# Optimization experiments

Measured on AMD Instinct MI355X. Metric: run time of the kernel, lower is better.

## Reference

```python
"""One inference step of a hybrid diffusion / flow-matching backbone (2 layers), shared weights.

Layer pattern (DEPTH layers, single mixer sub-layer each, adaLN-modulated pre-RMSNorm, gated residual):
  even layers: [multi-scale pooling mixer A (4 channel groups, windows 2/4/8/16) || 2-D neighbourhood
               attention B (8 heads, 8x16 clamped grid window + learned 2-D relative bias, plus all
               context keys in one softmax)], one combined input projection, one output projection.
  odd layers:  [short gated conv mixer C (width-3 depthwise) || Conformer conv module D (GLU, width-31
               depthwise, LayerNorm, swish)], one combined input projection, one output projection.
  Every branch carries a SiLU gate path of its own width (Mamba-block widening) instead of an FFN.
  Context tokens are an un-noised prefix: same weights, modulated by c_ctx, read only context tokens.

Inputs:
  x_prompt (BATCH, SEQ, D_MODEL)            context tokens of new requests (group i)
  x_sample (DEC_BATCH, DEC_SEQ, D_MODEL)    noisy latent tokens on a (DEC_SEQ//GRID_W, GRID_W) grid (group ii)
  cache_k, cache_v (DEC_BATCH, N_EVEN, N_HEADS_B, PAST_LEN, HEAD_DIM_B)  cached context keys/values
  c (DEC_BATCH, D_MODEL) conditioning vectors; c_ctx (D_MODEL,) learned context modulation vector
  followed by the weights.
Outputs (tuple):
  y_prompt  (BATCH, SEQ, D_MODEL)
  y_sample  (DEC_BATCH, DEC_SEQ, D_MODEL)
  new_cache_k (BATCH, N_EVEN, N_HEADS_B, SEQ, HEAD_DIM_B)
  new_cache_v (BATCH, N_EVEN, N_HEADS_B, SEQ, HEAD_DIM_B)
"""
import jax, jax.numpy as jnp
from jax import lax

D_MODEL = 1024
BATCH = 16
SEQ = 256
DEPTH = 2
DEC_BATCH = 2
DEC_SEQ = 1024
PAST_LEN = 256

GRID_W = 64
W_A = D_MODEL // 2
N_POOL_GROUPS = 4
POOL_GROUP = W_A // N_POOL_GROUPS
POOL_HALF = (1, 2, 4, 8)
N_HEADS_B = 8
HEAD_DIM_B = (D_MODEL // 2) // N_HEADS_B
W_B = N_HEADS_B * HEAD_DIM_B
WIN_H = 8
WIN_W = 16
W_C = D_MODEL // 2
W_D = D_MODEL // 2
CONV_C = 3
CONV_D = 31
N_EVEN = (DEPTH + 1) // 2
N_ODD = DEPTH // 2
IN_EVEN = 2 * W_A + 4 * W_B
IN_ODD = 4 * W_C + 3 * W_D
EPS = 1e-6


def rmsnorm(x, g):
    xf = x.astype(jnp.float32)
    y = xf * lax.rsqrt(jnp.mean(xf * xf, axis=-1, keepdims=True) + EPS)
    return (y * g.astype(jnp.float32)).astype(x.dtype)


def layernorm(x, g, b):
    xf = x.astype(jnp.float32)
    mu = jnp.mean(xf, axis=-1, keepdims=True)
    var = jnp.mean(jnp.square(xf - mu), axis=-1, keepdims=True)
    y = (xf - mu) * lax.rsqrt(var + EPS)
    return (y * g.astype(jnp.float32) + b.astype(jnp.float32)).astype(x.dtype)


def modulated_norm(x, cond, norm_g, w_mod, b_mod):
    m = jax.nn.silu(cond) @ w_mod + b_mod
    shift, scale, gate = jnp.split(m, 3, axis=-1)
    return rmsnorm(x, norm_g) * (1 + scale) + shift, gate


def depthwise_conv(x, w, width):
    return lax.conv_general_dilated(x, w[:, None, :], window_strides=(1,),
                                    padding=[(width // 2, width // 2)],
                                    dimension_numbers=('NWC', 'WIO', 'NWC'),
                                    feature_group_count=x.shape[-1])


def pool_mixer(u, w_pool, pool_scale):
    bsz, t, _ = u.shape
    uf = u.astype(jnp.float32).reshape(bsz, t, N_POOL_GROUPS, POOL_GROUP)
    cs = jnp.concatenate([jnp.zeros((bsz, 1, N_POOL_GROUPS, POOL_GROUP), jnp.float32),
                          jnp.cumsum(uf, axis=1)], axis=1)
    pos = jnp.arange(t)[:, None]
    half = jnp.array(POOL_HALF, dtype=jnp.int32)[None, :]
    lo = jnp.clip(pos - half, 0, t)
    hi = jnp.clip(pos + half, 0, t)
    gidx = jnp.arange(N_POOL_GROUPS)[None, :]
    win_sum = cs[:, hi, gidx] - cs[:, lo, gidx]
    mean = win_sum / (hi - lo).astype(jnp.float32)[None, :, :, None]
    p = (mean - uf).astype(u.dtype)
    y = jnp.einsum('btgc,gcd->btgd', p, w_pool).reshape(bsz, t, W_A)
    return y * pool_scale


def context_attention(q, k, v):
    bsz, l = q.shape[:2]
    s = jnp.einsum('bqhd,bkhd->bhqk', q, k).astype(jnp.float32) * (HEAD_DIM_B ** -0.5)
    p = jax.nn.softmax(s, axis=-1).astype(v.dtype)
    return jnp.einsum('bhqk,bkhd->bqhd', p, v).reshape(bsz, l, W_B)


def neighbourhood_attention(q, k, v, kc, vc, rpb):
    bsz, t = q.shape[:2]
    rows = t // GRID_W
    kh = min(WIN_H, rows)
    kw = min(WIN_W, GRID_W)
    qg = q.reshape(bsz, rows, GRID_W, N_HEADS_B, HEAD_DIM_B)
    kg = k.reshape(bsz, rows, GRID_W, N_HEADS_B, HEAD_DIM_B)
    vg = v.reshape(bsz, rows, GRID_W, N_HEADS_B, HEAD_DIM_B)
    r = jnp.arange(rows)
    row_idx = jnp.clip(r - kh // 2, 0, rows - kh)[:, None] + jnp.arange(kh)[None, :]
    k_band = kg[:, row_idx]
    v_band = vg[:, row_idx]
    col = jnp.arange(GRID_W)
    col_start = jnp.clip(col - kw // 2, 0, GRID_W - kw)
    col_ok = (col[None, :] >= col_start[:, None]) & (col[None, :] < col_start[:, None] + kw)
    dr = row_idx - r[:, None] + (WIN_H - 1)
    dc = jnp.clip(col[None, :] - col[:, None], -(WIN_W - 1), WIN_W - 1) + (WIN_W - 1)
    bias = rpb[:, dr[:, None, :, None], dc[None, :, None, :]].astype(jnp.float32)
    scale = HEAD_DIM_B ** -0.5
    s_loc = jnp.einsum('brqhd,brkwhd->bhrqkw', qg, k_band).astype(jnp.float32) * scale + bias
    s_loc = jnp.where(col_ok[:, None, :], s_loc, -jnp.inf)
    s_ctx = jnp.einsum('brqhd,bhld->bhrql', qg, kc).astype(jnp.float32) * scale
    n_loc = kh * GRID_W
    s = jnp.concatenate([s_loc.reshape(bsz, N_HEADS_B, rows, GRID_W, n_loc), s_ctx], axis=-1)
    p = jax.nn.softmax(s, axis=-1).astype(v.dtype)
    p_loc = p[..., :n_loc].reshape(bsz, N_HEADS_B, rows, GRID_W, kh, GRID_W)
    p_ctx = p[..., n_loc:]
    o = (jnp.einsum('bhrqkw,brkwhd->brqhd', p_loc, v_band)
         + jnp.einsum('bhrql,bhld->brqhd', p_ctx, vc))
    return o.reshape(bsz, t, W_B)


def even_layer(x, cond, ctx_kv, norm_g, w_mod, b_mod, w_in, w_pool, pool_scale, rpb, w_out):
    bsz, t, _ = x.shape
    h, gate = modulated_norm(x, cond, norm_g, w_mod, b_mod)
    proj = h @ w_in
    u_a, g_a, q, k, v, g_b = jnp.split(
        proj, [W_A, 2 * W_A, 2 * W_A + W_B, 2 * W_A + 2 * W_B, 2 * W_A + 3 * W_B], axis=-1)
    q = q.reshape(bsz, t, N_HEADS_B, HEAD_DIM_B)
    k = k.reshape(bsz, t, N_HEADS_B, HEAD_DIM_B)
    v = v.reshape(bsz, t, N_HEADS_B, HEAD_DIM_B)
    a_out = pool_mixer(u_a, w_pool, pool_scale) * jax.nn.silu(g_a)
    if ctx_kv is None:
        att = context_attention(q, k, v)
        kv = (k.transpose(0, 2, 1, 3), v.transpose(0, 2, 1, 3))
    else:
        att = neighbourhood_attention(q, k, v, ctx_kv[0], ctx_kv[1], rpb)
        kv = None
    b_out = att * jax.nn.silu(g_b)
    y = jnp.concatenate([a_out, b_out], axis=-1) @ w_out
    return x + gate * y, kv


def odd_layer(x, cond, norm_g, w_mod, b_mod, w_in, conv_c, conv_d, conv_d_b, ln_g, ln_b, w_out):
    h, gate = modulated_norm(x, cond, norm_g, w_mod, b_mod)
    proj = h @ w_in
    b_c, c_c, x_c, g_c, a_d, b_d, g_d = jnp.split(
        proj, [W_C, 2 * W_C, 3 * W_C, 4 * W_C, 4 * W_C + W_D, 4 * W_C + 2 * W_D], axis=-1)
    c_out = b_c * depthwise_conv(c_c * x_c, conv_c, CONV_C) * jax.nn.silu(g_c)
    z = depthwise_conv(a_d * jax.nn.sigmoid(b_d), conv_d, CONV_D) + conv_d_b
    z = jax.nn.silu(layernorm(z, ln_g, ln_b))
    d_out = z * jax.nn.silu(g_d)
    y = jnp.concatenate([c_out, d_out], axis=-1) @ w_out
    return x + gate * y


def setup_inputs(seed: int = 0) -> dict:
    key = jax.random.key(seed)
    ks = jax.random.split(key, 24)
    nrm = lambda k, s: jax.random.normal(k, s, jnp.float32)
    D = D_MODEL
    return {
        "x_prompt": nrm(ks[0], (BATCH, SEQ, D)),
        "x_sample": nrm(ks[1], (DEC_BATCH, DEC_SEQ, D)),
        "cache_k": nrm(ks[2], (DEC_BATCH, N_EVEN, N_HEADS_B, PAST_LEN, HEAD_DIM_B)),
        "cache_v": nrm(ks[3], (DEC_BATCH, N_EVEN, N_HEADS_B, PAST_LEN, HEAD_DIM_B)),
        "c": nrm(ks[4], (DEC_BATCH, D)),
        "c_ctx": nrm(ks[5], (D,)),
        "norm_g": 1.0 + 0.02 * nrm(ks[6], (DEPTH, D)),
        "w_mod": 0.5 * D ** -0.5 * nrm(ks[7], (DEPTH, D, 3 * D)),
        "b_mod": 0.02 * nrm(ks[8], (DEPTH, 3 * D)),
        "w_in_even": D ** -0.5 * nrm(ks[9], (N_EVEN, D, IN_EVEN)),
        "w_pool": POOL_GROUP ** -0.5 * nrm(ks[10], (N_EVEN, N_POOL_GROUPS, POOL_GROUP, POOL_GROUP)),
        "pool_scale": 1.0 + 0.1 * nrm(ks[11], (N_EVEN, W_A)),
        "rpb": 0.1 * nrm(ks[12], (N_EVEN, N_HEADS_B, 2 * WIN_H - 1, 2 * WIN_W - 1)),
        "w_out_even": (W_A + W_B) ** -0.5 * nrm(ks[13], (N_EVEN, W_A + W_B, D)),
        "w_in_odd": D ** -0.5 * nrm(ks[14], (N_ODD, D, IN_ODD)),
        "conv_c": CONV_C ** -0.5 * nrm(ks[15], (N_ODD, CONV_C, W_C)),
        "conv_d": CONV_D ** -0.5 * nrm(ks[16], (N_ODD, CONV_D, W_D)),
        "conv_d_b": 0.02 * nrm(ks[17], (N_ODD, W_D)),
        "ln_g": 1.0 + 0.02 * nrm(ks[18], (N_ODD, W_D)),
        "ln_b": 0.02 * nrm(ks[19], (N_ODD, W_D)),
        "w_out_odd": (W_C + W_D) ** -0.5 * nrm(ks[20], (N_ODD, W_C + W_D, D)),
        "final_g": 1.0 + 0.02 * nrm(ks[21], (D,)),
    }


def reference(x_prompt, x_sample, cache_k, cache_v, c, c_ctx, norm_g, w_mod, b_mod,
              w_in_even, w_pool, pool_scale, rpb, w_out_even, w_in_odd, conv_c, conv_d,
              conv_d_b, ln_g, ln_b, w_out_odd, final_g):
    cond_ctx = c_ctx[None, None, :]
    cond_lat = c[:, None, :]
    xp, xs = x_prompt, x_sample
    new_k, new_v = [], []
    for layer in range(DEPTH):
        i = layer // 2
        common = (norm_g[layer], w_mod[layer], b_mod[layer])
        if layer % 2 == 0:
            ew = (w_in_even[i], w_pool[i], pool_scale[i], rpb[i], w_out_even[i])
            xp, kv = even_layer(xp, cond_ctx, None, *common, *ew)
            new_k.append(kv[0])
            new_v.append(kv[1])
            xs, _ = even_layer(xs, cond_lat, (cache_k[:, i], cache_v[:, i]), *common, *ew)
        else:
            ow = (w_in_odd[i], conv_c[i], conv_d[i], conv_d_b[i], ln_g[i], ln_b[i], w_out_odd[i])
            xp = odd_layer(xp, cond_ctx, *common, *ow)
            xs = odd_layer(xs, cond_lat, *common, *ow)
    y_prompt = rmsnorm(xp, final_g)
    y_sample = rmsnorm(xs, final_g)
    new_cache_k = jnp.stack(new_k, axis=1)
    new_cache_v = jnp.stack(new_v, axis=1)
    return (y_prompt, y_sample, new_cache_k, new_cache_v)
```

## Files before the change

kernel.hip:

```cpp
#include <hip/hip_runtime.h>
#include <hip/hip_cooperative_groups.h>
#include <cstdio>
namespace cg = cooperative_groups;

#define PROBE_REPEAT 0x00
#define PROBE_SYNC2 0
#ifndef MULTI_LAUNCH
#define MULTI_LAUNCH 0
#endif

typedef unsigned short u16;
using bf16x8 = __attribute__((ext_vector_type(8))) short;
using f32x4 = __attribute__((ext_vector_type(4))) float;
using u32x4 = __attribute__((ext_vector_type(4))) unsigned;
using u32x2 = __attribute__((ext_vector_type(2))) unsigned;

constexpr int D = 1024;
constexpr int NP = 4096;
constexpr int NS = 2048;
constexpr int NTOK = NP + NS;
constexpr int IN_E = 3072;
constexpr int IN_O = 3584;
constexpr int NTHR = 256;
constexpr int SMEM_BYTES = 64 * 1024;

struct P {
  const float *x_prompt, *x_sample, *cache_k, *cache_v, *c, *c_ctx, *norm_g, *w_mod, *b_mod, *w_in_even, *w_pool,
      *pool_scale, *rpb, *w_out_even, *w_in_odd, *conv_c, *conv_d, *conv_d_b, *ln_g, *ln_b, *w_out_odd, *final_g;
  float* out;
  float* mod;
  u16 *wt_in_even, *wt_out_even, *wt_in_odd, *wt_out_odd, *wpt;
  u16 *h, *proj, *cat;
  u16 *kcb, *vcb;
  float *rowss;
  float *bias1;
  float* x1;
  unsigned* bar;
  unsigned long long use_cg;
};

typedef __bf16 hbf2 __attribute__((ext_vector_type(2)));
typedef float hf2 __attribute__((ext_vector_type(2)));
__device__ __forceinline__ unsigned pack2(float a, float b) {
  const hf2 v = {a, b};
  return __builtin_bit_cast(unsigned, __builtin_convertvector(v, hbf2));
}
__device__ __forceinline__ u16 f2bf(float f) { return (u16)(pack2(f, 0.f) & 0xffffu); }
__device__ __forceinline__ float bf2f(u16 h) { return __uint_as_float(((unsigned)h) << 16); }
using nf4 = __attribute__((ext_vector_type(4))) float;
__device__ __forceinline__ float4 ld_nt(const float* p) {
  const nf4 v = __builtin_nontemporal_load(reinterpret_cast<const nf4*>(p));
  return make_float4(v.x, v.y, v.z, v.w);
}
__device__ __forceinline__ void st_nt(float* p, float4 v) {
  nf4 q; q.x = v.x; q.y = v.y; q.z = v.z; q.w = v.w;
  __builtin_nontemporal_store(q, reinterpret_cast<nf4*>(p));
}
__device__ __forceinline__ float bflo(unsigned u) { return __uint_as_float(u << 16); }
__device__ __forceinline__ float bfhi(unsigned u) { return __uint_as_float(u & 0xffff0000u); }
__device__ __forceinline__ float silu_f(float x) { return x * __builtin_amdgcn_rcpf(1.f + __expf(-x)); }
__device__ __forceinline__ float sigmoid_f(float x) { return __builtin_amdgcn_rcpf(1.f + __expf(-x)); }
__device__ __forceinline__ float wave_sum(float v) {
#pragma unroll
  for (int o = 32; o >= 1; o >>= 1) v += __shfl_xor(v, o);
  return v;
}
__device__ __forceinline__ int cond_of_token(int tok) { return tok < NP ? 0 : 1 + ((tok - NP) >> 10); }

__device__ void mod_unit(const P& p, int u, float* sm) {
  const int layer = u / 96, cg32 = u % 96;
  const int tid = threadIdx.x;
  float* sc = sm;
  float* red = sm + 3 * 1024;
  __syncthreads();
#pragma unroll
  for (int q = 0; q < 12; ++q) {
    const int i = tid + q * NTHR;
    const int cv = i >> 10, k = i & 1023;
    const float v = (cv == 0) ? p.c_ctx[k] : p.c[(cv - 1) * 1024 + k];
    sc[i] = silu_f(v);
  }
  __syncthreads();
  const int cq = tid & 7, ks = tid >> 3;
  const float* W = p.w_mod + (size_t)layer * 1024 * 3072 + cg32 * 32 + cq * 4;
  float a[3][4] = {};
#pragma unroll 8
  for (int i = 0; i < 32; ++i) {
    int k = ks * 32 + i;
    const nf4 wq = __builtin_nontemporal_load(reinterpret_cast<const nf4*>(W + (size_t)k * 3072));
    float4 w = make_float4(wq.x, wq.y, wq.z, wq.w);
#pragma unroll
    for (int cv = 0; cv < 3; ++cv) {
      float s = sc[cv * 1024 + k];
      a[cv][0] += s * w.x; a[cv][1] += s * w.y; a[cv][2] += s * w.z; a[cv][3] += s * w.w;
    }
  }
#pragma unroll
  for (int cv = 0; cv < 3; ++cv)
#pragma unroll
    for (int j = 0; j < 4; ++j) {
      float v = a[cv][j];
      v += __shfl_xor(v, 8); v += __shfl_xor(v, 16); v += __shfl_xor(v, 32);
      a[cv][j] = v;
    }
  const int lane = tid & 63, wid = tid >> 6;
  if (lane < 8) {
#pragma unroll
    for (int cv = 0; cv < 3; ++cv)
#pragma unroll
      for (int j = 0; j < 4; ++j) red[wid * 96 + cv * 32 + lane * 4 + j] = a[cv][j];
  }
  __syncthreads();
  if (tid < 96) {
    int cv = tid >> 5, col = tid & 31;
    float v = red[tid] + red[96 + tid] + red[192 + tid] + red[288 + tid];
    int n = cg32 * 32 + col;
    v += p.b_mod[layer * 3072 + n];
    p.mod[(layer * 3 + cv) * 3072 + n] = v;
  }
}

__device__ __forceinline__ int perm_row_general(int s) {
  const int tile = s >> 7, c = s & 127, wc = c >> 6, q = c & 63;
  const int n = ((q >> 5) << 1) | ((q >> 2) & 1), i = (((q >> 3) & 3) << 2) | (q & 3);
  return tile * 128 + wc * 64 + n * 16 + i;
}
__device__ __forceinline__ int perm_row_odd(int s) {
  if (s >= 3072) return perm_row_general(s);
  const int region = s >> 9, ch = s & 511;
  const int type = (region == 0 || region == 3) ? 0 : (region <= 2 ? 1 : 2);
  const int member = (region == 0 || region == 1 || region == 4) ? 0 : 1;
  const int chunk = ch >> 6, wc = (ch >> 5) & 1, cw = ch & 31;
  const int n = member * 2 + ((cw >> 2) & 1), i = ((cw >> 3) << 2) | (cw & 3);
  return (type * 8 + chunk) * 128 + wc * 64 + n * 16 + i;
}
template <int MODE>
__device__ void transpose_tile(const float* __restrict__ src, u16* __restrict__ dst, int K, int N, int t, float* sm) {
  const int tid = threadIdx.x;
  const int ntn = N >> 6;
  const int k0 = (t / ntn) * 64, n0 = (t % ntn) * 64;
  __syncthreads();
  {
    const int r = tid >> 4, c4 = tid & 15;
#pragma unroll
    for (int i = 0; i < 4; ++i) {
      int k = r + 16 * i;
      const nf4 vq = __builtin_nontemporal_load(reinterpret_cast<const nf4*>(src + (size_t)(k0 + k) * N + n0 + c4 * 4));
      float4 v = make_float4(vq.x, vq.y, vq.z, vq.w);
      float* d = sm + k * 65 + c4 * 4;
      d[0] = v.x; d[1] = v.y; d[2] = v.z; d[3] = v.w;
    }
  }
  __syncthreads();
  {
    const int kc = tid & 7, nl = tid >> 3;
#pragma unroll
    for (int i = 0; i < 2; ++i) {
      int n = nl + 32 * i;
      float v[8];
#pragma unroll
      for (int j = 0; j < 8; ++j) v[j] = sm[(kc * 8 + j) * 65 + n];
      u32x4 o;
      o.x = pack2(v[0], v[1]); o.y = pack2(v[2], v[3]); o.z = pack2(v[4], v[5]); o.w = pack2(v[6], v[7]);
      const int drow = MODE == 0 ? (n0 + n) : (MODE == 1 ? perm_row_general(n0 + n) : perm_row_odd(n0 + n));
      *reinterpret_cast<u32x4*>(dst + (size_t)drow * K + k0 + kc * 8) = o;
    }
  }
}

__device__ void phase0(const P& p, char* smem) {
  float* sm = reinterpret_cast<float*>(smem);
  constexpr int T0 = 192, T1 = T0 + 768, T2 = T1 + 256, T3 = T2 + 896, T4 = T3 + 256, T5 = T4 + 16;
  for (int u = blockIdx.x; u < T5; u += gridDim.x) {
    if (u < T0) mod_unit(p, u, sm);
    else if (u < T1) transpose_tile<1>(p.w_in_even, p.wt_in_even, 1024, 3072, u - T0, sm);
    else if (u < T2) transpose_tile<1>(p.w_out_even, p.wt_out_even, 1024, 1024, u - T1, sm);
    else if (u < T3) transpose_tile<2>(p.w_in_odd, p.wt_in_odd, 1024, 3584, u - T2, sm);
    else if (u < T4) transpose_tile<1>(p.w_out_odd, p.wt_out_odd, 1024, 1024, u - T3, sm);
    else { int t = u - T4; int g = t >> 2; transpose_tile<0>(p.w_pool + g * 16384, p.wpt + g * 16384, 128, 128, t & 3, sm); }
  }
}

__device__ void phase_norm(const P& p, int layer, const float* xa, const float* xb) {
  const int lane = threadIdx.x & 63, wid = threadIdx.x >> 6;
  if (layer == 0) {
    for (int prow = blockIdx.x * 4 + wid; prow < IN_O; prow += gridDim.x * 4) {
      const u16* wrow = p.wt_in_odd + (size_t)prow * D + lane * 16;
      const u32x4 w0 = *reinterpret_cast<const u32x4*>(wrow), w1 = *reinterpret_cast<const u32x4*>(wrow + 8);
      const float wf[16] = {bflo(w0.x), bfhi(w0.x), bflo(w0.y), bfhi(w0.y), bflo(w0.z), bfhi(w0.z), bflo(w0.w), bfhi(w0.w),
                            bflo(w1.x), bfhi(w1.x), bflo(w1.y), bfhi(w1.y), bflo(w1.z), bfhi(w1.z), bflo(w1.w), bfhi(w1.w)};
#pragma unroll
      for (int cv = 0; cv < 3; ++cv) {
        const float* sh = p.mod + (size_t)(3 + cv) * 3072 + lane * 16;
        float a = 0.f;
#pragma unroll
        for (int q = 0; q < 4; ++q) {
          const float4 s4 = *reinterpret_cast<const float4*>(sh + q * 4);
          a += s4.x * wf[q * 4] + s4.y * wf[q * 4 + 1] + s4.z * wf[q * 4 + 2] + s4.w * wf[q * 4 + 3];
        }
        a = wave_sum(a);
        if (lane == 0) p.bias1[cv * IN_O + prow] = a;
      }
    }
    for (int i = blockIdx.x * NTHR + threadIdx.x; i < 2 * 32768; i += gridDim.x * NTHR) {
      const float* src = (i < 32768 ? p.cache_k : p.cache_v) + (size_t)(i & 32767) * 8;
      u16* dst = (i < 32768 ? p.kcb : p.vcb) + (size_t)(i & 32767) * 8;
      const float4 a = ld_nt(src), c = ld_nt(src + 4);
      u32x4 o; o.x = pack2(a.x, a.y); o.y = pack2(a.z, a.w); o.z = pack2(c.x, c.y); o.w = pack2(c.z, c.w);
      *reinterpret_cast<u32x4*>(dst) = o;
    }
  }
  const float* g = p.norm_g + layer * 1024;
  for (int tok = blockIdx.x * 4 + wid; tok < NTOK; tok += gridDim.x * 4) {
    const float* x = tok < NP ? xa + (size_t)tok * D : xb + (size_t)(tok - NP) * D;
    const float* m = p.mod + (size_t)(layer * 3 + cond_of_token(tok)) * 3072;
    float4 v[4], ggv[4], shv[4], scv[4];
    float ss = 0.f;
#pragma unroll
    for (int i = 0; i < 4; ++i) {
      const int k = i * 256 + lane * 4;
      v[i] = *reinterpret_cast<const float4*>(x + k);
      ggv[i] = *reinterpret_cast<const float4*>(g + k);
      shv[i] = *reinterpret_cast<const float4*>(m + k);
      scv[i] = *reinterpret_cast<const float4*>(m + 1024 + k);
    }
#pragma unroll
    for (int i = 0; i < 4; ++i) ss += v[i].x * v[i].x + v[i].y * v[i].y + v[i].z * v[i].z + v[i].w * v[i].w;
    ss = wave_sum(ss);
    const float rinv = rsqrtf(ss * (1.f / 1024.f) + 1e-6f);
#pragma unroll
    for (int i = 0; i < 4; ++i) {
      const int k = i * 256 + lane * 4;
      const float4 gg = ggv[i], sh = shv[i], sc = scv[i];
      float h0 = v[i].x * rinv * gg.x * (1.f + sc.x) + sh.x;
      float h1 = v[i].y * rinv * gg.y * (1.f + sc.y) + sh.y;
      float h2 = v[i].z * rinv * gg.z * (1.f + sc.z) + sh.z;
      float h3 = v[i].w * rinv * gg.w * (1.f + sc.w) + sh.w;
      u32x2 o; o.x = pack2(h0, h1); o.y = pack2(h2, h3);
      *reinterpret_cast<u32x2*>(p.h + (size_t)tok * D + k) = o;
    }
  }
}

template <int EPI, int BM>
__device__ void gemm_phase(const P& p, const u16* __restrict__ A, const u16* __restrict__ Bt, int N, char* smem) {
  constexpr int K = 1024, BK = 64;
  const int tid = threadIdx.x, wid = tid >> 6, lane = tid & 63, wr = wid >> 1, wc = wid & 1, fr = lane & 15, fq = lane >> 4;
  const int NT = N >> 7;
  constexpr int MI = BM / 32;
  constexpr int NAL = BM / 32;
  const int ntiles = (NTOK / BM) * NT;
  const int srow = tid >> 3;
  const int schunk = (tid & 7) ^ ((tid >> 4) & 7);
  const u16* ga = nullptr; const u16* gb = nullptr;
  if ((int)blockIdx.x < ntiles) {
    const int mt0 = blockIdx.x / NT, nt0 = blockIdx.x % NT;
    ga = A + (size_t)(mt0 * BM + srow) * K + schunk * 8;
    gb = Bt + (size_t)(nt0 * 128 + srow) * K + schunk * 8;
    __syncthreads();
#pragma unroll
// ... 26 lines not shown
          const int mtn = tn / NT, ntn = tn % NT;
          ga = A + (size_t)(mtn * BM + srow) * K + schunk * 8;
          gb = Bt + (size_t)(ntn * 128 + srow) * K + schunk * 8;
#pragma unroll
          for (int i = 0; i < NAL; ++i)
            __builtin_amdgcn_global_load_lds((const unsigned*)(ga + (size_t)(32 * i) * K), (unsigned*)(smem + i * 4096 + tid * 16), 16, 0, 0);
#pragma unroll
          for (int i = 0; i < 4; ++i)
            __builtin_amdgcn_global_load_lds((const unsigned*)(gb + (size_t)(32 * i) * K), (unsigned*)(smem + 16384 + i * 4096 + tid * 16), 16, 0, 0);
        }
      }
#pragma unroll
      for (int kk = 0; kk < 2; ++kk) {
        bf16x8 af[MI], bfr[4];
#pragma unroll
        for (int m = 0; m < MI; ++m) {
          const int r = wr * (BM / 2) + m * 16 + fr;
          af[m] = *reinterpret_cast<const bf16x8*>(SA + r * 128 + (((kk * 4 + fq) ^ ((r >> 1) & 7)) << 4));
        }
#pragma unroll
        for (int n = 0; n < 4; ++n) {
          const int r = wc * 64 + n * 16 + fr;
          bfr[n] = *reinterpret_cast<const bf16x8*>(SB + r * 128 + (((kk * 4 + fq) ^ ((r >> 1) & 7)) << 4));
        }
#pragma unroll
        for (int m = 0; m < MI; ++m)
#pragma unroll
          for (int n = 0; n < 4; ++n) acc[m][n] = __builtin_amdgcn_mfma_f32_16x16x32_bf16(bfr[n], af[m], acc[m][n], 0, 0, 0);
      }
    }
    if (EPI == 0) {
      const bool gate_tile = (nt >= 4 && nt < 8) || nt >= 20;
#pragma unroll
      for (int m = 0; m < MI; ++m) {
        const int row = brow + wr * (BM / 2) + m * 16 + fr;
#pragma unroll
        for (int np = 0; np < 2; ++np) {
          const int col = bcol + wc * 64 + np * 32 + fq * 8;
          float v[8];
#pragma unroll
          for (int j = 0; j < 4; ++j) { v[j] = acc[m][np * 2][j]; v[4 + j] = acc[m][np * 2 + 1][j]; }
          if (gate_tile) {
#pragma unroll
            for (int j = 0; j < 8; ++j) v[j] = silu_f(v[j]);
          }
          u32x4 o; o.x = pack2(v[0], v[1]); o.y = pack2(v[2], v[3]); o.z = pack2(v[4], v[5]); o.w = pack2(v[6], v[7]);
          *reinterpret_cast<u32x4*>(p.proj + (size_t)row * IN_E + col) = o;
          if (brow < NP && nt >= 12 && nt < 20) {
            const bool isv = nt >= 16;
            float* dst = p.out + (size_t)NTOK * D + (isv ? (size_t)16 * 8 * 256 * 64 : 0);
            const int cc = col - (isv ? 2048 : 1536);
            const int b = row >> 8, tt = row & 255, hh = cc >> 6, dd = cc & 63;
            float* d2 = dst + (((size_t)b * 8 + hh) * 256 + tt) * 64 + dd;
            st_nt(d2, make_float4(v[0], v[1], v[2], v[3]));
            st_nt(d2 + 4, make_float4(v[4], v[5], v[6], v[7]));
          }
        }
      }
    } else if (EPI == 2) {
      {
        const int cv = cond_of_token(brow);
        float rinv[MI];
#pragma unroll
        for (int m = 0; m < MI; ++m) {
          const float* rs = p.rowss + (size_t)(brow + wr * (BM / 2) + m * 16 + fr) * 16;
          const float4 a = *reinterpret_cast<const float4*>(rs), b2 = *reinterpret_cast<const float4*>(rs + 4);
          const float4 c2 = *reinterpret_cast<const float4*>(rs + 8), d2 = *reinterpret_cast<const float4*>(rs + 12);
          const float tot = (a.x + a.y + a.z + a.w) + (b2.x + b2.y + b2.z + b2.w) + (c2.x + c2.y + c2.z + c2.w) + (d2.x + d2.y + d2.z + d2.w);
          rinv[m] = rsqrtf(tot * (1.f / 1024.f) + 1e-6f);
        }
#pragma unroll
        for (int n = 0; n < 4; ++n) {
          const float4 bz = *reinterpret_cast<const float4*>(p.bias1 + (size_t)cv * IN_O + bcol + wc * 64 + n * 16 + fq * 4);
#pragma unroll
          for (int m = 0; m < MI; ++m) {
            acc[m][n][0] = acc[m][n][0] * rinv[m] + bz.x; acc[m][n][1] = acc[m][n][1] * rinv[m] + bz.y;
            acc[m][n][2] = acc[m][n][2] * rinv[m] + bz.z; acc[m][n][3] = acc[m][n][3] * rinv[m] + bz.w;
          }
        }
      }
      if (nt < 24) {
        const int type = nt >> 3, chunk = nt & 7;
#pragma unroll
        for (int m = 0; m < MI; ++m) {
          const int row = brow + wr * (BM / 2) + m * 16 + fr;
          float v[8];
#pragma unroll
          for (int nl = 0; nl < 2; ++nl)
#pragma unroll
            for (int j = 0; j < 4; ++j) {
              const float a = acc[m][nl][j], b = acc[m][2 + nl][j];
              v[nl * 4 + j] = type == 0 ? a * silu_f(b) : (type == 1 ? a * b : a * sigmoid_f(b));
            }
          u32x4 o; o.x = pack2(v[0], v[1]); o.y = pack2(v[2], v[3]); o.z = pack2(v[4], v[5]); o.w = pack2(v[6], v[7]);
          *reinterpret_cast<u32x4*>(p.proj + (size_t)row * 2048 + type * 512 + chunk * 64 + wc * 32 + fq * 8) = o;
        }
      } else {
#pragma unroll
        for (int m = 0; m < MI; ++m) {
          const int row = brow + wr * (BM / 2) + m * 16 + fr;
#pragma unroll
          for (int np = 0; np < 2; ++np) {
            float v[8];
#pragma unroll
            for (int j = 0; j < 4; ++j) { v[j] = silu_f(acc[m][np * 2][j]); v[4 + j] = silu_f(acc[m][np * 2 + 1][j]); }
            u32x4 o; o.x = pack2(v[0], v[1]); o.y = pack2(v[2], v[3]); o.z = pack2(v[4], v[5]); o.w = pack2(v[6], v[7]);
            *reinterpret_cast<u32x4*>(p.proj + (size_t)row * 2048 + 1536 + (nt - 24) * 128 + wc * 64 + np * 32 + fq * 8) = o;
          }
        }
      }
    } else {
      const int layer = (EPI == 1) ? 0 : 1;
      float ssq[MI] = {};
#pragma unroll
      for (int np = 0; np < 2; ++np) {
        const int col = bcol + wc * 64 + np * 32 + fq * 8;
        float4 n0 = {}, n1 = {};
        if (EPI == 1) { n0 = *reinterpret_cast<const float4*>(p.norm_g + 1024 + col); n1 = *reinterpret_cast<const float4*>(p.norm_g + 1024 + col + 4); }
#pragma unroll
        for (int m = 0; m < MI; ++m) {
          const int row = brow + wr * (BM / 2) + m * 16 + fr;
          const int cv = cond_of_token(row);
          const float* gate = p.mod + (size_t)(layer * 3 + cv) * 3072 + 2048 + col;
          const float4 g0 = *reinterpret_cast<const float4*>(gate);
          const float4 g1 = *reinterpret_cast<const float4*>(gate + 4);
          const float* xin = (EPI == 1) ? (row < NP ? p.x_prompt + (size_t)row * D + col : p.x_sample + (size_t)(row - NP) * D + col)
                                        : p.x1 + (size_t)row * D + col;
          const float4 x0 = ld_nt(xin);
          const float4 x1v = ld_nt(xin + 4);
          float4 o0, o1;
          o0.x = x0.x + g0.x * acc[m][np * 2][0]; o0.y = x0.y + g0.y * acc[m][np * 2][1];
          o0.z = x0.z + g0.z * acc[m][np * 2][2]; o0.w = x0.w + g0.w * acc[m][np * 2][3];
          o1.x = x1v.x + g1.x * acc[m][np * 2 + 1][0]; o1.y = x1v.y + g1.y * acc[m][np * 2 + 1][1];
          o1.z = x1v.z + g1.z * acc[m][np * 2 + 1][2]; o1.w = x1v.w + g1.w * acc[m][np * 2 + 1][3];
          float* xo = p.x1 + (size_t)row * D + col;
          *reinterpret_cast<float4*>(xo) = o0;
          *reinterpret_cast<float4*>(xo + 4) = o1;
          if (EPI == 1) {
            const float* sc = p.mod + (size_t)(3 + cv) * 3072 + 1024 + col;
            const float4 s0 = *reinterpret_cast<const float4*>(sc), s1 = *reinterpret_cast<const float4*>(sc + 4);
            ssq[m] += o0.x * o0.x + o0.y * o0.y + o0.z * o0.z + o0.w * o0.w + o1.x * o1.x + o1.y * o1.y + o1.z * o1.z + o1.w * o1.w;
            u32x4 hv;
            hv.x = pack2(o0.x * n0.x * (1.f + s0.x), o0.y * n0.y * (1.f + s0.y)); hv.y = pack2(o0.z * n0.z * (1.f + s0.z), o0.w * n0.w * (1.f + s0.w));
            hv.z = pack2(o1.x * n1.x * (1.f + s1.x), o1.y * n1.y * (1.f + s1.y)); hv.w = pack2(o1.z * n1.z * (1.f + s1.z), o1.w * n1.w * (1.f + s1.w));
            *reinterpret_cast<u32x4*>(p.h + (size_t)row * D + col) = hv;
          }
        }
      }
      if (EPI == 1) {
#pragma unroll
        for (int m = 0; m < MI; ++m) {
          float v = ssq[m];
          v += __shfl_xor(v, 16); v += __shfl_xor(v, 32);
          if (fq == 0) p.rowss[(size_t)(brow + wr * (BM / 2) + m * 16 + fr) * 16 + nt * 2 + wc] = v;
        }
      }
    }
  }
}

template <int MODE>
__device__ void attn_unit(const P& p, int u, char* smem) {
  const int tid = threadIdx.x, wid = tid >> 6, lane = tid & 63, fr = lane & 15, fq = lane >> 4;
  char* Ks = smem;
  char* Vr = smem + 16384;
  float* rpl = reinterpret_cast<float*>(smem + 16384 + 20480);
  int h, qtok0, b, r = 0;
  if (MODE == 0) { b = u >> 5; h = (u >> 2) & 7; qtok0 = b * 256 + (u & 3) * 64; }
  else { b = u >> 7; r = (u >> 3) & 15; h = u & 7; qtok0 = NP + b * 1024 + r * 64; }
  constexpr int NSS = MODE == 0 ? 2 : 6;
  const int c0 = wid * 16;
  int ksc = c0 - 8; ksc = ksc < 0 ? 0 : (ksc > 32 ? 32 : ksc);
  const int rs = (r - 4) < 0 ? 0 : ((r - 4) > 8 ? 8 : (r - 4));
  bf16x8 qf[2];
  {
    const u16* q = p.proj + (size_t)(qtok0 + wid * 16 + fr) * IN_E + 1024 + h * 64 + fq * 8;
    qf[0] = *reinterpret_cast<const bf16x8*>(q);
    qf[1] = *reinterpret_cast<const bf16x8*>(q + 32);
  }
  u32x2 gbv[4];
#pragma unroll
  for (int dt = 0; dt < 4; ++dt)
    gbv[dt] = *reinterpret_cast<const u32x2*>(p.proj + (size_t)(qtok0 + wid * 16 + fr) * IN_E + 2560 + h * 64 + dt * 16 + fq * 4);
  const int cq = c0 + fr;
  int cstart = cq - 8; cstart = cstart < 0 ? 0 : (cstart > 48 ? 48 : cstart);
  float mrun = -1e30f, lrun = 0.f;
  f32x4 o[4] = {};
  const float scale = 0.125f;
  const int krow = tid >> 3, kchunk = tid & 7;
  const int vkey = tid & 127, vdh = tid >> 7;
  u32x4 kr[4], vr[4];
  auto prefetch = [&](int ss) {
    const u16* kb; const u16* vb; int ld;
    if (MODE == 0) { kb = p.proj + (size_t)(b * 256 + ss * 128) * IN_E + 1536 + h * 64; vb = kb + 512; ld = IN_E; }
    else if (ss < 4) { kb = p.proj + (size_t)(NP + b * 1024 + (rs + ss * 2) * 64) * IN_E + 1536 + h * 64; vb = kb + 512; ld = IN_E; }
    else { kb = p.kcb + ((size_t)(b * 8 + h) * 256 + (ss - 4) * 128) * 64; vb = p.vcb + ((size_t)(b * 8 + h) * 256 + (ss - 4) * 128) * 64; ld = 64; }
#pragma unroll
    for (int i = 0; i < 4; ++i) kr[i] = *reinterpret_cast<const u32x4*>(kb + (size_t)(krow + 32 * i) * ld + kchunk * 8);
#pragma unroll
    for (int i = 0; i < 4; ++i) vr[i] = *reinterpret_cast<const u32x4*>(vb + (size_t)vkey * ld + vdh * 32 + i * 8);
  };
  prefetch(0);
  if (MODE == 1) {
    __syncthreads();
    for (int i = tid; i < 15 * 31; i += NTHR) rpl[i] = p.rpb[h * 465 + i];
  }
#pragma unroll 1
  for (int ss = 0; ss < NSS; ++ss) {
    const bool local = (MODE == 1 && ss < 4);
    __syncthreads();
#pragma unroll
    for (int i = 0; i < 4; ++i) {
      const int row = krow + 32 * i;
      *reinterpret_cast<u32x4*>(Ks + row * 128 + ((kchunk ^ ((row >> 1) & 7)) << 4)) = kr[i];
    }
    {
      char* vrow = Vr + vkey * 160 + vdh * 64;
#pragma unroll
      for (int i = 0; i < 4; ++i) *reinterpret_cast<u32x4*>(vrow + i * 16) = vr[i];
    }
    if (ss + 1 < NSS) prefetch(ss + 1);
    __syncthreads();
#pragma unroll
    for (int s2 = 0; s2 < 2; ++s2) {
      const int nchunk = local ? 1 : 2;
      const int kbase = local ? ksc : 0;
      const float* rp = rpl + (rs + ss * 2 + s2 - r + 7) * 31 + 15 - cq;
      for (int ch = 0; ch < nchunk; ++ch) {
        f32x4 sv[2];
#pragma unroll
        for (int t2 = 0; t2 < 2; ++t2) {
          const int koff = kbase + ch * 32 + t2 * 16;
          const int row = s2 * 64 + koff + fr;
          const int sw = (row >> 1) & 7;
          const bf16x8 kf0 = *reinterpret_cast<const bf16x8*>(Ks + row * 128 + ((fq ^ sw) << 4));
          const bf16x8 kf1 = *reinterpret_cast<const bf16x8*>(Ks + row * 128 + (((4 + fq) ^ sw) << 4));
          f32x4 z = {0.f, 0.f, 0.f, 0.f};
          z = __builtin_amdgcn_mfma_f32_16x16x32_bf16(kf0, qf[0], z, 0, 0, 0);
          z = __builtin_amdgcn_mfma_f32_16x16x32_bf16(kf1, qf[1], z, 0, 0, 0);
          if (local) {
#pragma unroll
            for (int j = 0; j < 4; ++j) {
              const int ck = koff + fq * 4 + j;
              int dcl = ck - cq; dcl = dcl < -15 ? -15 : (dcl > 15 ? 15 : dcl);
              const float bias = rp[dcl + cq];
              const bool ok = (ck >= cstart) && (ck < cstart + 16);
              z[j] = ok ? z[j] * scale + bias : -1e30f;
            }
          } else {
#pragma unroll
            for (int j = 0; j < 4; ++j) z[j] *= scale;
          }
          sv[t2] = z;
        }
        float mx = fmaxf(fmaxf(fmaxf(sv[0][0], sv[0][1]), fmaxf(sv[0][2], sv[0][3])), fmaxf(fmaxf(sv[1][0], sv[1][1]), fmaxf(sv[1][2], sv[1][3])));
        mx = fmaxf(mx, __shfl_xor(mx, 16));
        mx = fmaxf(mx, __shfl_xor(mx, 32));
        const float mnew = fmaxf(mrun, mx);
        const float corr = __expf(mrun - mnew);
        mrun = mnew;
        float pv[8];
        float psum = 0.f;
#pragma unroll
        for (int j = 0; j < 4; ++j) { pv[j] = __expf(sv[0][j] - mnew); pv[4 + j] = __expf(sv[1][j] - mnew); }
#pragma unroll
        for (int j = 0; j < 8; ++j) psum += pv[j];
        lrun = lrun * corr + psum;
        u32x4 pk;
        pk.x = pack2(pv[0], pv[1]); pk.y = pack2(pv[2], pv[3]); pk.z = pack2(pv[4], pv[5]); pk.w = pack2(pv[6], pv[7]);
        const bf16x8 pfrag = __builtin_bit_cast(bf16x8, pk);
        const int k0 = kbase + ch * 32;
#pragma unroll
        for (int dt = 0; dt < 4; ++dt) {
          const char* vp = Vr + (s2 * 64 + k0 + fq * 4 + (fr >> 2)) * 160 + (dt * 16 + (fr & 3) * 4) * 2;
          typedef short v4i16_t __attribute__((ext_vector_type(4)));
          const v4i16_t t0 = __builtin_amdgcn_ds_read_tr16_b64_v4i16((__attribute__((address_space(3))) v4i16_t*)vp);
          const v4i16_t t1 = __builtin_amdgcn_ds_read_tr16_b64_v4i16((__attribute__((address_space(3))) v4i16_t*)(vp + 16 * 160));
          const u32x2 v0 = __builtin_bit_cast(u32x2, t0), v1 = __builtin_bit_cast(u32x2, t1);
          u32x4 vv; vv.x = v0.x; vv.y = v0.y; vv.z = v1.x; vv.w = v1.y;
          f32x4 oo = o[dt];
          oo[0] *= corr; oo[1] *= corr; oo[2] *= corr; oo[3] *= corr;
          o[dt] = __builtin_amdgcn_mfma_f32_16x16x32_bf16(__builtin_bit_cast(bf16x8, vv), pfrag, oo, 0, 0, 0);
        }
      }
    }
  }
  lrun += __shfl_xor(lrun, 16);
  lrun += __shfl_xor(lrun, 32);
  const float linv = 1.f / lrun;
  const int tok = qtok0 + wid * 16 + fr;
#pragma unroll
  for (int dt = 0; dt < 4; ++dt) {
    const int dd = h * 64 + dt * 16 + fq * 4;
    const u32x2 gb = gbv[dt];
    float r0 = o[dt][0] * linv * bflo(gb.x);
    float r1 = o[dt][1] * linv * bfhi(gb.x);
    float r2 = o[dt][2] * linv * bflo(gb.y);
    float r3 = o[dt][3] * linv * bfhi(gb.y);
    u32x2 ov; ov.x = pack2(r0, r1); ov.y = pack2(r2, r3);
    *reinterpret_cast<u32x2*>(p.cat + (size_t)tok * D + 512 + dd) = ov;
  }
}

template <int G>
__device__ void pool_unit(const P& p, int tile, char* smem) {
  constexpr int HALF = 1 << G;
  constexpr int NR = 64 + 2 * HALF;
  int tid = threadIdx.x;
  asm volatile("" : "+v"(tid));
  const int wid = tid >> 6, lane = tid & 63, fr = lane & 15, fq = lane >> 4;
  char* U = smem;
  char* W = smem + 80 * 272;
  const int T0 = tile * 64;
  int sb, se;
  if (T0 < NP) { sb = T0 & ~255; se = sb + 256; } else { sb = NP + ((T0 - NP) & ~1023); se = sb + 1024; }
  __syncthreads();
  {
    constexpr int NIT = (NR * 16 + NTHR - 1) / NTHR;
    u32x4 sv[NIT];
#pragma unroll
    for (int i = 0; i < NIT; ++i) {
      const int c = tid + i * NTHR, rr = c >> 4, c16 = c & 15;
      int tt = T0 - HALF + rr; tt = tt < sb ? sb : (tt >= se ? se - 1 : tt);
      sv[i] = *reinterpret_cast<const u32x4*>(p.proj + (size_t)tt * IN_E + G * 128 + c16 * 8);
    }
#pragma unroll
    for (int i = 0; i < NIT; ++i) {
      const int c = tid + i * NTHR, rr = c >> 4, c16 = c & 15;
      if (c < NR * 16) *reinterpret_cast<u32x4*>(U + rr * 272 + c16 * 16) = sv[i];
    }
  }
// ... 134 lines not shown
    for (int i = 0; i < 8; ++i) z[i] = bias;
    const u16* Gh = G + hf * 8 * 512 + ch;
#pragma unroll
    for (int r = 0; r < 38; ++r) {
      const unsigned gv = *reinterpret_cast<const unsigned*>(Gh + r * 512);
      const float g0 = bflo(gv), g1 = bfhi(gv);
#pragma unroll
      for (int i = 0; i < 8; ++i) {
        const int j = r - i;
        if (j >= 0 && j <= 30) { z[i].x += w[j].x * g0; z[i].y += w[j].y * g1; }
      }
    }
    float* rd = red + hf * 64;
#pragma unroll
    for (int i = 0; i < 8; ++i) {
      const float sv2 = wave_sum(z[i].x + z[i].y);
      if (lane == 0) rd[wid * 8 + i] = sv2;
    }
    __syncthreads();
    float mu[8];
#pragma unroll
    for (int i = 0; i < 8; ++i) mu[i] = (rd[i] + rd[8 + i] + rd[16 + i] + rd[24 + i]) * (1.f / 512.f);
#pragma unroll
    for (int i = 0; i < 8; ++i) {
      const float d0 = z[i].x - mu[i], d1 = z[i].y - mu[i];
      const float sv2 = wave_sum(d0 * d0 + d1 * d1);
      if (lane == 0) rd[32 + wid * 8 + i] = sv2;
    }
    __syncthreads();
#pragma unroll
    for (int i = 0; i < 8; ++i) {
      const float rstd = rsqrtf((rd[32 + i] + rd[40 + i] + rd[48 + i] + rd[56 + i]) * (1.f / 512.f) + 1e-6f);
      const int tok = t0 + hf * 8 + i;
      const unsigned gd = gdw[hf * 8 + i];
      const float l0 = (z[i].x - mu[i]) * rstd * lg.x + lb.x;
      const float l1 = (z[i].y - mu[i]) * rstd * lg.y + lb.y;
      *reinterpret_cast<unsigned*>(p.cat + (size_t)tok * D + 512 + ch) = pack2(silu_f(l0) * bflo(gd), silu_f(l1) * bfhi(gd));
    }
  }
}

__device__ void phase_odd_mix(const P& p, char* smem) {
  for (int u = blockIdx.x; u < NTOK / 16; u += gridDim.x) odd_unit(p, u, smem);
}

__device__ void phase_final(const P& p) {
  const int lane = threadIdx.x & 63, wid = threadIdx.x >> 6;
  for (int tok = blockIdx.x * 4 + wid; tok < NTOK; tok += gridDim.x * 4) {
    const float* x = p.x1 + (size_t)tok * D;
    float4 v[4];
    float ss = 0.f;
#pragma unroll
    for (int i = 0; i < 4; ++i) {
      v[i] = ld_nt(x + i * 256 + lane * 4);
      ss += v[i].x * v[i].x + v[i].y * v[i].y + v[i].z * v[i].z + v[i].w * v[i].w;
    }
    ss = wave_sum(ss);
    const float rinv = rsqrtf(ss * (1.f / 1024.f) + 1e-6f);
#pragma unroll
    for (int i = 0; i < 4; ++i) {
      const int k = i * 256 + lane * 4;
      float4 gg = *reinterpret_cast<const float4*>(p.final_g + k);
      float4 o = make_float4(v[i].x * rinv * gg.x, v[i].y * rinv * gg.y, v[i].z * rinv * gg.z, v[i].w * rinv * gg.w);
      st_nt(p.out + (size_t)tok * D + k, o);
    }
  }
}

#define XB_TMO      128
#define XB_XCNT(j)  (256  + 64 * (j))
#define XB_XSUB(j)  (1280 + 64 * (j))
#define XB_XGEN(j)  (2304 + 64 * (j))
#define XB_TOP      3328
#define XB_TOPGEN   3392
#define XCD_BAR_WORDS 3456
#define XB_SPIN_CAP (1u << 18)
#define LAS __attribute__((address_space(3)))

__device__ __forceinline__ unsigned xb_ld(unsigned* p)              { return __hip_atomic_load(p, __ATOMIC_RELAXED, __HIP_MEMORY_SCOPE_AGENT); }
__device__ __forceinline__ unsigned xb_add(unsigned* p, unsigned v) { return __hip_atomic_fetch_add(p, v, __ATOMIC_RELAXED, __HIP_MEMORY_SCOPE_AGENT); }
__device__ __forceinline__ unsigned xb_xcc_id() { return (unsigned)__builtin_amdgcn_s_getreg((3 << 11) | 20) & 0xFu; }
#define XB_SPIN(cond, bar) do { unsigned _sp = 0; while (cond) { __builtin_amdgcn_s_sleep(1); \
    if ((++_sp & 255u) == 0u) { if (xb_ld(&(bar)[XB_TMO])) break; if (_sp > XB_SPIN_CAP) { atomicAdd(&(bar)[XB_TMO], 1u); break; } } } } while (0)

struct XcdBarrier {
    unsigned* bar; unsigned x;
    unsigned nloc, nx;
    volatile unsigned* st;
};

__device__ __forceinline__ XcdBarrier xcd_barrier_post(unsigned* bar, volatile unsigned* st) {
    XcdBarrier b; b.bar = bar; b.x = xb_xcc_id(); b.st = st; b.nloc = 0u; b.nx = 0u;
    if (threadIdx.x == 0) (void)xb_add(&bar[XB_XCNT(b.x)], 1u);
    return b;
}
__device__ __forceinline__ void xcd_barrier_complete(unsigned* bar, unsigned x, unsigned& nloc, unsigned& nx) {
    const unsigned G = gridDim.x * gridDim.y * gridDim.z;
    unsigned sum, cnt, mine, sp = 0u;
    for (;;) {
        sum = 0u; cnt = 0u; mine = 0u;
#pragma unroll
        for (unsigned j = 0; j < 16; ++j) { const unsigned c = xb_ld(&bar[XB_XCNT(j)]); sum += c; cnt += (c > 0u) ? 1u : 0u; mine = (j == x) ? c : mine; }
        if (sum == G) break;
        __builtin_amdgcn_s_sleep(1);
        if ((++sp & 255u) == 0u) { if (xb_ld(&bar[XB_TMO])) break; if (sp > XB_SPIN_CAP) { atomicAdd(&bar[XB_TMO], 1u); break; } }
    }
    nloc = mine > 0u ? mine : 1u; nx = cnt > 0u ? cnt : 1u;
}

__device__ __forceinline__ void xcd_barrier(XcdBarrier& b) {
    asm volatile("s_waitcnt vmcnt(0)" ::: "memory");
    __syncthreads();
    if (threadIdx.x == 0) {
        unsigned* bar = b.bar;
        __builtin_amdgcn_s_waitcnt(0);
        unsigned nloc = b.nloc, nx = b.nx;
        if (nloc == 0u) { xcd_barrier_complete(bar, b.x, nloc, nx); b.nloc = nloc; b.nx = nx; }
        const unsigned old = xb_add(&bar[XB_XSUB(b.x)], 1u);
        const unsigned gen = old / nloc;
        if (old + 1u == (gen + 1u) * nloc) {
            __builtin_amdgcn_fence(__ATOMIC_RELEASE, "agent");
            asm volatile("s_waitcnt vmcnt(0)" ::: "memory");
            const unsigned og = xb_add(&bar[XB_TOP], 1u);
            const unsigned tg = og / nx;
            if (og + 1u == (tg + 1u) * nx) xb_add(&bar[XB_TOPGEN], 1u);
            else XB_SPIN(xb_ld(&bar[XB_TOPGEN]) == tg, bar);
            __builtin_amdgcn_fence(__ATOMIC_ACQUIRE, "agent");
            xb_add(&bar[XB_XGEN(b.x)], 1u);
            asm volatile("s_waitcnt vmcnt(0)" ::: "memory");
        } else {
            XB_SPIN(xb_ld(&bar[XB_XGEN(b.x)]) == gen, bar);
            __builtin_amdgcn_fence(__ATOMIC_ACQUIRE, "agent");
            asm volatile("s_waitcnt vmcnt(0)" ::: "memory");
        }
    }
    __syncthreads();
}


template <int PH>
__device__ __forceinline__ void run_phase(const P& p, char* smem) {
  if (PH == 0) phase0(p, smem);
  if (PH == 1) phase_norm(p, 0, p.x_prompt, p.x_sample);
  if (PH == 2) gemm_phase<0, 128>(p, p.h, p.wt_in_even, IN_E, smem);
  if (PH == 3) phase_even_mix(p, smem);
  if (PH == 4) gemm_phase<1, 96>(p, p.cat, p.wt_out_even, D, smem);
  if (PH == 6) gemm_phase<2, 128>(p, p.h, p.wt_in_odd, IN_O, smem);
  if (PH == 7) phase_odd_mix(p, smem);
  if (PH == 8) gemm_phase<3, 96>(p, p.cat, p.wt_out_odd, D, smem);
  if (PH == 9) phase_final(p);
}

__global__ void __launch_bounds__(NTHR, 2) mega_kernel(P p) {
  __shared__ __attribute__((aligned(16))) char smem[SMEM_BYTES];
  cg::grid_group grid = cg::this_grid();
  XcdBarrier xb = xcd_barrier_post(p.bar, (volatile unsigned*)(p.bar + XCD_BAR_WORDS + 64 * blockIdx.x));
  if (p.use_cg) grid.sync();
#define RUNP(PH) do { run_phase<PH>(p, smem); if ((PROBE_REPEAT >> PH) & 1) { xcd_barrier(xb); run_phase<PH>(p, smem); } } while (0)
#define GSYNC() do { xcd_barrier(xb); if (PROBE_SYNC2) xcd_barrier(xb); } while (0)
  RUNP(0); GSYNC();
  RUNP(1); GSYNC();
  RUNP(2); GSYNC();
  RUNP(3); GSYNC();
  RUNP(4); GSYNC();
  RUNP(6); GSYNC();
  RUNP(7); GSYNC();
  run_phase<8>(p, smem); GSYNC();
  RUNP(9);
}

template <int PH>
__global__ void __launch_bounds__(NTHR, 2) phase_kernel(P p) {
  __shared__ __attribute__((aligned(16))) char smem[SMEM_BYTES];
  run_phase<PH>(p, smem);
}

constexpr int BAR_TOTAL_WORDS = XCD_BAR_WORDS + 64 * 2048;
static inline size_t align_up(size_t x) { return (x + 255) & ~(size_t)255; }

extern "C" void kernel_launch(void* const* d_in, const int* in_sizes, int n_in, void* d_out, int out_size, void* d_ws,
                              size_t ws_size, hipStream_t stream) {
  P p{};
  const float** f = reinterpret_cast<const float**>(&p);
  for (int i = 0; i < 22; ++i) f[i] = (const float*)d_in[i];
  p.out = (float*)d_out;
  char* w = (char*)d_ws;
  size_t off = 0;
  p.mod = (float*)(w + off); off = align_up(off + (size_t)2 * 3 * 3072 * 4);
  p.wt_in_even = (u16*)(w + off); off = align_up(off + (size_t)IN_E * D * 2);
  p.wt_out_even = (u16*)(w + off); off = align_up(off + (size_t)D * D * 2);
  p.wt_in_odd = (u16*)(w + off); off = align_up(off + (size_t)IN_O * D * 2);
  p.wt_out_odd = (u16*)(w + off); off = align_up(off + (size_t)D * D * 2);
  p.wpt = (u16*)(w + off); off = align_up(off + (size_t)4 * 128 * 128 * 2);
  p.h = (u16*)(w + off); off = align_up(off + (size_t)NTOK * D * 2);
  p.proj = (u16*)(w + off); off = align_up(off + (size_t)NTOK * IN_O * 2);
  p.cat = (u16*)(w + off); off = align_up(off + (size_t)NTOK * D * 2);
  p.x1 = (float*)(w + off); off = align_up(off + (size_t)NTOK * D * 4);
  p.kcb = (u16*)(w + off); off = align_up(off + (size_t)262144 * 2);
  p.vcb = (u16*)(w + off); off = align_up(off + (size_t)262144 * 2);
  p.rowss = (float*)(w + off); off = align_up(off + (size_t)NTOK * 16 * 4);
// ... 32 lines not shown
```

Baseline: 329.4 us.

## Drop nontemporal accesses, transpose V in LDS, per-row bias, smaller odd GEMM tile

Replaces the nontemporal loads and stores with plain cached vector accesses in the cache conversion, the KV write-out, the residual epilogue and the final norm. The attention unit now writes V into LDS already transposed (padded stride 72) and reads it with ordinary 64-bit loads instead of ds_read_tr16 transpose reads. The EPI==2 epilogue looks up the conditioning bias per row rather than once per tile, which makes it correct for tiles that cross a condition boundary. The odd input GEMM tile size drops from 128 to 96. Together these mix a change in cache policy, an LDS layout change with scalar 16-bit scatter stores, a correctness fix and a tile-size knob.

```diff
diff --git a/kernel.hip b/kernel.hip
--- a/kernel.hip
+++ b/kernel.hip
@@ -47,15 +47,6 @@
 }
 __device__ __forceinline__ u16 f2bf(float f) { return (u16)(pack2(f, 0.f) & 0xffffu); }
 __device__ __forceinline__ float bf2f(u16 h) { return __uint_as_float(((unsigned)h) << 16); }
-using nf4 = __attribute__((ext_vector_type(4))) float;
-__device__ __forceinline__ float4 ld_nt(const float* p) {
-  const nf4 v = __builtin_nontemporal_load(reinterpret_cast<const nf4*>(p));
-  return make_float4(v.x, v.y, v.z, v.w);
-}
-__device__ __forceinline__ void st_nt(float* p, float4 v) {
-  nf4 q; q.x = v.x; q.y = v.y; q.z = v.z; q.w = v.w;
-  __builtin_nontemporal_store(q, reinterpret_cast<nf4*>(p));
-}
 __device__ __forceinline__ float bflo(unsigned u) { return __uint_as_float(u << 16); }
 __device__ __forceinline__ float bfhi(unsigned u) { return __uint_as_float(u & 0xffff0000u); }
 __device__ __forceinline__ float silu_f(float x) { return x * __builtin_amdgcn_rcpf(1.f + __expf(-x)); }
@@ -87,6 +78,7 @@
 #pragma unroll 8
   for (int i = 0; i < 32; ++i) {
     int k = ks * 32 + i;
+    using nf4 = __attribute__((ext_vector_type(4))) float;
     const nf4 wq = __builtin_nontemporal_load(reinterpret_cast<const nf4*>(W + (size_t)k * 3072));
     float4 w = make_float4(wq.x, wq.y, wq.z, wq.w);
 #pragma unroll
@@ -145,6 +137,7 @@
 #pragma unroll
     for (int i = 0; i < 4; ++i) {
       int k = r + 16 * i;
+      using nf4 = __attribute__((ext_vector_type(4))) float;
       const nf4 vq = __builtin_nontemporal_load(reinterpret_cast<const nf4*>(src + (size_t)(k0 + k) * N + n0 + c4 * 4));
       float4 v = make_float4(vq.x, vq.y, vq.z, vq.w);
       float* d = sm + k * 65 + c4 * 4;
@@ -205,7 +198,7 @@
     for (int i = blockIdx.x * NTHR + threadIdx.x; i < 2 * 32768; i += gridDim.x * NTHR) {
       const float* src = (i < 32768 ? p.cache_k : p.cache_v) + (size_t)(i & 32767) * 8;
       u16* dst = (i < 32768 ? p.kcb : p.vcb) + (size_t)(i & 32767) * 8;
-      const float4 a = ld_nt(src), c = ld_nt(src + 4);
+      const float4 a = *reinterpret_cast<const float4*>(src), c = *reinterpret_cast<const float4*>(src + 4);
       u32x4 o; o.x = pack2(a.x, a.y); o.y = pack2(a.z, a.w); o.z = pack2(c.x, c.y); o.w = pack2(c.z, c.w);
       *reinterpret_cast<u32x4*>(dst) = o;
     }
@@ -338,18 +331,20 @@
             const int cc = col - (isv ? 2048 : 1536);
             const int b = row >> 8, tt = row & 255, hh = cc >> 6, dd = cc & 63;
             float* d2 = dst + (((size_t)b * 8 + hh) * 256 + tt) * 64 + dd;
-            st_nt(d2, make_float4(v[0], v[1], v[2], v[3]));
-            st_nt(d2 + 4, make_float4(v[4], v[5], v[6], v[7]));
+            *reinterpret_cast<float4*>(d2) = make_float4(v[0], v[1], v[2], v[3]);
+            *reinterpret_cast<float4*>(d2 + 4) = make_float4(v[4], v[5], v[6], v[7]);
           }
         }
       }
     } else if (EPI == 2) {
       {
-        const int cv = cond_of_token(brow);
         float rinv[MI];
+        int cvm[MI];
 #pragma unroll
         for (int m = 0; m < MI; ++m) {
-          const float* rs = p.rowss + (size_t)(brow + wr * (BM / 2) + m * 16 + fr) * 16;
+          const int row = brow + wr * (BM / 2) + m * 16 + fr;
+          cvm[m] = cond_of_token(row);
+          const float* rs = p.rowss + (size_t)row * 16;
           const float4 a = *reinterpret_cast<const float4*>(rs), b2 = *reinterpret_cast<const float4*>(rs + 4);
           const float4 c2 = *reinterpret_cast<const float4*>(rs + 8), d2 = *reinterpret_cast<const float4*>(rs + 12);
           const float tot = (a.x + a.y + a.z + a.w) + (b2.x + b2.y + b2.z + b2.w) + (c2.x + c2.y + c2.z + c2.w) + (d2.x + d2.y + d2.z + d2.w);
@@ -357,9 +352,9 @@
         }
 #pragma unroll
         for (int n = 0; n < 4; ++n) {
-          const float4 bz = *reinterpret_cast<const float4*>(p.bias1 + (size_t)cv * IN_O + bcol + wc * 64 + n * 16 + fq * 4);
 #pragma unroll
           for (int m = 0; m < MI; ++m) {
+            const float4 bz = *reinterpret_cast<const float4*>(p.bias1 + (size_t)cvm[m] * IN_O + bcol + wc * 64 + n * 16 + fq * 4);
             acc[m][n][0] = acc[m][n][0] * rinv[m] + bz.x; acc[m][n][1] = acc[m][n][1] * rinv[m] + bz.y;
             acc[m][n][2] = acc[m][n][2] * rinv[m] + bz.z; acc[m][n][3] = acc[m][n][3] * rinv[m] + bz.w;
           }
@@ -412,8 +407,8 @@
           const float4 g1 = *reinterpret_cast<const float4*>(gate + 4);
           const float* xin = (EPI == 1) ? (row < NP ? p.x_prompt + (size_t)row * D + col : p.x_sample + (size_t)(row - NP) * D + col)
                                         : p.x1 + (size_t)row * D + col;
-          const float4 x0 = ld_nt(xin);
-          const float4 x1v = ld_nt(xin + 4);
+          const float4 x0 = *reinterpret_cast<const float4*>(xin);
+          const float4 x1v = *reinterpret_cast<const float4*>(xin + 4);
           float4 o0, o1;
           o0.x = x0.x + g0.x * acc[m][np * 2][0]; o0.y = x0.y + g0.y * acc[m][np * 2][1];
           o0.z = x0.z + g0.z * acc[m][np * 2][2]; o0.w = x0.w + g0.w * acc[m][np * 2][3];
@@ -449,8 +444,8 @@
 __device__ void attn_unit(const P& p, int u, char* smem) {
   const int tid = threadIdx.x, wid = tid >> 6, lane = tid & 63, fr = lane & 15, fq = lane >> 4;
   char* Ks = smem;
-  char* Vr = smem + 16384;
-  float* rpl = reinterpret_cast<float*>(smem + 16384 + 20480);
+  u16* Vt = reinterpret_cast<u16*>(smem + 16384);
+  float* rpl = reinterpret_cast<float*>(smem + 16384 + 18432);
   int h, qtok0, b, r = 0;
   if (MODE == 0) { b = u >> 5; h = (u >> 2) & 7; qtok0 = b * 256 + (u & 3) * 64; }
   else { b = u >> 7; r = (u >> 3) & 15; h = u & 7; qtok0 = NP + b * 1024 + r * 64; }
@@ -501,14 +496,22 @@
       *reinterpret_cast<u32x4*>(Ks + row * 128 + ((kchunk ^ ((row >> 1) & 7)) << 4)) = kr[i];
     }
     {
-      char* vrow = Vr + vkey * 160 + vdh * 64;
-#pragma unroll
-      for (int i = 0; i < 4; ++i) *reinterpret_cast<u32x4*>(vrow + i * 16) = vr[i];
+      u16* vt = Vt + (vkey >> 6) * 4608 + (vdh * 32) * 72 + (vkey & 63);
+#pragma unroll
+      for (int i = 0; i < 4; ++i) {
+        const unsigned w[4] = {vr[i].x, vr[i].y, vr[i].z, vr[i].w};
+#pragma unroll
+        for (int j = 0; j < 4; ++j) {
+          vt[(i * 8 + 2 * j) * 72] = (u16)(w[j] & 0xffff);
+          vt[(i * 8 + 2 * j + 1) * 72] = (u16)(w[j] >> 16);
+        }
+      }
     }
     if (ss + 1 < NSS) prefetch(ss + 1);
     __syncthreads();
 #pragma unroll
     for (int s2 = 0; s2 < 2; ++s2) {
+      const u16* Vs = Vt + s2 * 4608;
       const int nchunk = local ? 1 : 2;
       const int kbase = local ? ksc : 0;
       const float* rp = rpl + (rs + ss * 2 + s2 - r + 7) * 31 + 15 - cq;
@@ -558,11 +561,9 @@
         const int k0 = kbase + ch * 32;
 #pragma unroll
         for (int dt = 0; dt < 4; ++dt) {
-          const char* vp = Vr + (s2 * 64 + k0 + fq * 4 + (fr >> 2)) * 160 + (dt * 16 + (fr & 3) * 4) * 2;
-          typedef short v4i16_t __attribute__((ext_vector_type(4)));
-          const v4i16_t t0 = __builtin_amdgcn_ds_read_tr16_b64_v4i16((__attribute__((address_space(3))) v4i16_t*)vp);
-          const v4i16_t t1 = __builtin_amdgcn_ds_read_tr16_b64_v4i16((__attribute__((address_space(3))) v4i16_t*)(vp + 16 * 160));
-          const u32x2 v0 = __builtin_bit_cast(u32x2, t0), v1 = __builtin_bit_cast(u32x2, t1);
+          const u16* vp = Vs + (dt * 16 + fr) * 72 + k0 + fq * 4;
+          u32x2 v0 = *reinterpret_cast<const u32x2*>(vp);
+          u32x2 v1 = *reinterpret_cast<const u32x2*>(vp + 16);
           u32x4 vv; vv.x = v0.x; vv.y = v0.y; vv.z = v1.x; vv.w = v1.y;
           f32x4 oo = o[dt];
           oo[0] *= corr; oo[1] *= corr; oo[2] *= corr; oo[3] *= corr;
@@ -803,7 +804,7 @@
     float ss = 0.f;
 #pragma unroll
     for (int i = 0; i < 4; ++i) {
-      v[i] = ld_nt(x + i * 256 + lane * 4);
+      v[i] = *reinterpret_cast<const float4*>(x + i * 256 + lane * 4);
       ss += v[i].x * v[i].x + v[i].y * v[i].y + v[i].z * v[i].z + v[i].w * v[i].w;
     }
     ss = wave_sum(ss);
@@ -813,7 +814,7 @@
       const int k = i * 256 + lane * 4;
       float4 gg = *reinterpret_cast<const float4*>(p.final_g + k);
       float4 o = make_float4(v[i].x * rinv * gg.x, v[i].y * rinv * gg.y, v[i].z * rinv * gg.z, v[i].w * rinv * gg.w);
-      st_nt(p.out + (size_t)tok * D + k, o);
+      *reinterpret_cast<float4*>(p.out + (size_t)tok * D + k) = o;
     }
   }
 }
@@ -896,7 +897,7 @@
   if (PH == 2) gemm_phase<0, 128>(p, p.h, p.wt_in_even, IN_E, smem);
   if (PH == 3) phase_even_mix(p, smem);
   if (PH == 4) gemm_phase<1, 96>(p, p.cat, p.wt_out_even, D, smem);
-  if (PH == 6) gemm_phase<2, 128>(p, p.h, p.wt_in_odd, IN_O, smem);
+  if (PH == 6) gemm_phase<2, 96>(p, p.h, p.wt_in_odd, IN_O, smem);
   if (PH == 7) phase_odd_mix(p, smem);
   if (PH == 8) gemm_phase<3, 96>(p, p.cat, p.wt_out_odd, D, smem);
   if (PH == 9) phase_final(p);
```

Result: no change. 327.2 us (-0.7%).
